# Kernel tuning notes

Measured on AMD Instinct MI355X. Metric: run time of the kernel, lower is better.

## Reference

```python
"""One inference step of a 1-layer hybrid decoder trunk with parallel head groups (Hymba-style).

Each layer computes:
  h = RMSNorm(x)
  p = h @ w_in                      # one combined projection, columns split among head groups
  group A (4 heads): GLA gated linear attention with a low-rank data-dependent gate
  group B (4 heads): HGRN2 gated linear recurrence with state expansion and a learned lower bound
  x = x + concat(o_A, o_B) @ w_o    # one output projection
  x = x + SwiGLU(RMSNorm(x))
followed by a final RMSNorm.

Both mixers are evaluated with the same chunkwise form, where chunks only group positions:
each token reads the state updated by itself and every earlier token, exactly as in the
per-token recurrence S_t = diag(a_t) S_{t-1} + k_t v_t^T, o_t = S_t^T q_t.

Inputs:
  x_prompt   (BATCH, SEQ, D_MODEL)         new sequences, positions 0..SEQ-1, zero initial state
  x_sample   (DEC_BATCH, DEC_SEQ, D_MODEL) new tokens at positions PAST_LEN..PAST_LEN+DEC_SEQ-1
  state_gla  (DEPTH, DEC_BATCH, H_A, DK_A, DV_A)  GLA recurrent state after PAST_LEN tokens
  state_hgrn (DEPTH, DEC_BATCH, H_B, DK_B, DV_B)  HGRN2 recurrent state after PAST_LEN tokens
  weights (leading DEPTH axis where per layer).

Outputs (tuple):
  y_prompt             (BATCH, SEQ, D_MODEL)
  y_sample             (DEC_BATCH, DEC_SEQ, D_MODEL)
  new_state_gla_prompt  (DEPTH, BATCH, H_A, DK_A, DV_A)
  new_state_hgrn_prompt (DEPTH, BATCH, H_B, DK_B, DV_B)
  new_state_gla_sample  (DEPTH, DEC_BATCH, H_A, DK_A, DV_A)
  new_state_hgrn_sample (DEPTH, DEC_BATCH, H_B, DK_B, DV_B)
"""
import jax, jax.numpy as jnp
from jax import lax

D_MODEL = 1024
BATCH = 8
SEQ = 2048
DEPTH = 1
DEC_BATCH = 128
DEC_SEQ = 8

H_A = 4
DK_A = D_MODEL // 16
DV_A = D_MODEL // 8
GATE_RANK = 16
GATE_NORM = 16.0
H_B = 4
DK_B = D_MODEL // 8
DV_B = D_MODEL // 8
D_FF = -(-8 * D_MODEL // (3 * 256)) * 256
CHUNK = 32
EPS = 1e-6
SPLIT_SIZES = (H_A * DK_A, H_A * DK_A, H_A * DV_A, H_A * DV_A, GATE_RANK,
               H_B * DK_B, H_B * DK_B, H_B * DV_B, H_B * DV_B)
D_IN = sum(SPLIT_SIZES)


def rmsnorm(x, g):
    xf = x.astype(jnp.float32)
    y = xf * lax.rsqrt(jnp.mean(xf * xf, axis=-1, keepdims=True) + EPS) * g.astype(jnp.float32)
    return y.astype(x.dtype)


def head_rmsnorm(o, g):
    return o * lax.rsqrt(jnp.mean(o * o, axis=-1, keepdims=True) + EPS) * g.astype(jnp.float32)


def chunk_gated_linear(q, k, v, log_a, s0):
    """S_t = diag(exp(log_a_t)) S_{t-1} + k_t v_t^T ; o_t = S_t^T q_t (inclusive of t).
    q, k, log_a: (B, T, H, K); v: (B, T, H, V); s0: (B, H, K, V). Returns o (B,T,H,V), S_T."""
    B, T, H, K = q.shape
    n = -(-T // CHUNK)
    pad = n * CHUNK - T
    f32 = jnp.float32
    q, k, v, log_a = (t.astype(f32) for t in (q, k, v, log_a))
    if pad:
        pw = ((0, 0), (0, pad), (0, 0), (0, 0))
        q, k, v, log_a = (jnp.pad(t, pw) for t in (q, k, v, log_a))

    def to_chunks(t):
        return t.reshape(B, n, CHUNK, H, t.shape[-1]).transpose(1, 0, 3, 2, 4)

    qc, kc, vc = to_chunks(q), to_chunks(k), to_chunks(v)
    bc = jnp.cumsum(to_chunks(log_a), axis=3)
    mask = jnp.tril(jnp.ones((CHUNK, CHUNK), dtype=bool))

    def step(S, xs):
        qi, ki, vi, bi = xs
        q_in = qi * jnp.exp(bi)
        k_in = ki * jnp.exp(-bi)
        att = jnp.where(mask, jnp.einsum('bhtk,bhsk->bhts', q_in, k_in), 0.0)
        o = jnp.einsum('bhtk,bhkv->bhtv', q_in, S) + jnp.einsum('bhts,bhsv->bhtv', att, vi)
        b_last = bi[:, :, -1:, :]
        S = jnp.exp(b_last[:, :, 0, :])[..., None] * S + jnp.einsum(
            'bhsk,bhsv->bhkv', ki * jnp.exp(b_last - bi), vi)
        return S, o

    S, o = lax.scan(step, s0.astype(f32), (qc, kc, vc, bc))
    o = o.transpose(1, 0, 3, 2, 4).reshape(B, n * CHUNK, H, -1)[:, :T]
    return o, S


def mixer(h, s_gla, s_hgrn, w_in, w_a2, b_a, lb, onorm_a, onorm_b, w_o):
    B, T, _ = h.shape
    idx, acc = [], 0
    for s in SPLIT_SIZES[:-1]:
        acc += s
        idx.append(acc)
    p = h @ w_in
    qa, ka, va, ga, lra, qb, fb, ib, gb = jnp.split(p.astype(jnp.float32), idx, axis=-1)

    qa = qa.reshape(B, T, H_A, DK_A) * (DK_A ** -0.5)
    ka = ka.reshape(B, T, H_A, DK_A)
    va = va.reshape(B, T, H_A, DV_A)
    log_alpha = jax.nn.log_sigmoid(lra @ w_a2.astype(jnp.float32) + b_a.astype(jnp.float32)) / GATE_NORM
    log_alpha = log_alpha.reshape(B, T, H_A, DK_A)
    oa, sa = chunk_gated_linear(qa, ka, va, log_alpha, s_gla)
    oa = head_rmsnorm(oa, onorm_a) * jax.nn.silu(ga.reshape(B, T, H_A, DV_A))

    qb = jax.nn.silu(qb.reshape(B, T, H_B, DK_B))
    f = lb + (1.0 - lb) * jax.nn.sigmoid(fb.reshape(B, T, H_B, DK_B))
    kb = 1.0 - f
    ib = ib.reshape(B, T, H_B, DV_B)
    ob, sb = chunk_gated_linear(qb, kb, ib, jnp.log(f), s_hgrn)
    ob = head_rmsnorm(ob, onorm_b) * jax.nn.silu(gb.reshape(B, T, H_B, DV_B))

    o = jnp.concatenate([oa.reshape(B, T, H_A * DV_A), ob.reshape(B, T, H_B * DV_B)], axis=-1)
    return o.astype(h.dtype) @ w_o, sa, sb


def swiglu(h, w1, w3, w2):
    return (jax.nn.silu(h @ w1) * (h @ w3)) @ w2


def trunk(x, s_gla, s_hgrn, norm_mix, w_in, w_a2, b_a, lb_all, onorm_a, onorm_b, w_o,
          norm_ffn, w1, w3, w2, norm_final):
    sa_list, sb_list = [], []
    for l in range(DEPTH):
        lb = lb_all[l].reshape(H_B, DK_B)
        m, sa, sb = mixer(rmsnorm(x, norm_mix[l]), s_gla[l], s_hgrn[l], w_in[l], w_a2[l], b_a[l],
                          lb, onorm_a[l], onorm_b[l], w_o[l])
        x = x + m
        x = x + swiglu(rmsnorm(x, norm_ffn[l]), w1[l], w3[l], w2[l])
        sa_list.append(sa)
        sb_list.append(sb)
    return rmsnorm(x, norm_final), jnp.stack(sa_list), jnp.stack(sb_list)


def setup_inputs(seed: int = 0) -> dict:
    key = jax.random.key(seed)
    ks = jax.random.split(key, 20)
    f32 = jnp.float32
    nrm = lambda k, shape, s: jax.random.normal(k, shape, f32) * s
    return {
        "x_prompt": nrm(ks[0], (BATCH, SEQ, D_MODEL), 1.0),
        "x_sample": nrm(ks[1], (DEC_BATCH, DEC_SEQ, D_MODEL), 1.0),
        "state_gla": nrm(ks[2], (DEPTH, DEC_BATCH, H_A, DK_A, DV_A), 2.0),
        "state_hgrn": nrm(ks[3], (DEPTH, DEC_BATCH, H_B, DK_B, DV_B), 0.5),
        "norm_mix": 1.0 + nrm(ks[4], (DEPTH, D_MODEL), 0.02),
        "w_in": nrm(ks[5], (DEPTH, D_MODEL, D_IN), D_MODEL ** -0.5),
        "w_a2": nrm(ks[6], (DEPTH, GATE_RANK, H_A * DK_A), GATE_RANK ** -0.5),
        "b_a": nrm(ks[7], (DEPTH, H_A * DK_A), 0.01),
        "lb_param": nrm(ks[8], (DEPTH + 1, H_B * DK_B), 1.0),
        "onorm_a": 1.0 + nrm(ks[9], (DEPTH, DV_A), 0.02),
        "onorm_b": 1.0 + nrm(ks[10], (DEPTH, DV_B), 0.02),
        "w_o": nrm(ks[11], (DEPTH, D_MODEL, D_MODEL), D_MODEL ** -0.5),
        "norm_ffn": 1.0 + nrm(ks[12], (DEPTH, D_MODEL), 0.02),
        "w1": nrm(ks[13], (DEPTH, D_MODEL, D_FF), D_MODEL ** -0.5),
        "w3": nrm(ks[14], (DEPTH, D_MODEL, D_FF), D_MODEL ** -0.5),
        "w2": nrm(ks[15], (DEPTH, D_FF, D_MODEL), D_FF ** -0.5),
        "norm_final": 1.0 + nrm(ks[16], (D_MODEL,), 0.02),
    }


def reference(x_prompt, x_sample, state_gla, state_hgrn, norm_mix, w_in, w_a2, b_a, lb_param,
              onorm_a, onorm_b, w_o, norm_ffn, w1, w3, w2, norm_final):
    lb_all = jnp.cumsum(jax.nn.softmax(lb_param.astype(jnp.float32), axis=0), axis=0)
    zeros_a = jnp.zeros((DEPTH, BATCH, H_A, DK_A, DV_A), jnp.float32)
    zeros_b = jnp.zeros((DEPTH, BATCH, H_B, DK_B, DV_B), jnp.float32)
    weights = (norm_mix, w_in, w_a2, b_a, lb_all, onorm_a, onorm_b, w_o, norm_ffn, w1, w3, w2, norm_final)
    y_prompt, sa_p, sb_p = trunk(x_prompt, zeros_a, zeros_b, *weights)
    y_sample, sa_s, sb_s = trunk(x_sample, state_gla, state_hgrn, *weights)
    return (y_prompt, y_sample, sa_p, sb_p, sa_s, sb_s)
```

## Files before the change

### kernel.hip

```cpp
#include <hip/hip_runtime.h>
#include <hip/hip_cooperative_groups.h>
#include <cstdio>
#include <cstdint>
namespace cg = cooperative_groups;
namespace pg8 {
#define PG8_LAS __attribute__((address_space(3)))
typedef unsigned short bf16_t;
typedef short bf16x8 __attribute__((ext_vector_type(8)));
typedef float f32x4 __attribute__((ext_vector_type(4)));
typedef unsigned u32x4 __attribute__((ext_vector_type(4)));
constexpr int BM = 256, BK = 64, HALF = 128, HTB = HALF * BK * 2  , STAGE_BYTES = 8 * HTB, NXCD = 8, WGM = 8;

__host__ __device__ __forceinline__ int lds_byte(int r, int c) { const int st = (r >> 4) * 2 + (c >> 5), rr = r & 15, cc = c & 31, ob = rr * 64 + cc * 2; return st * 1024 + (ob ^ (((ob >> 9) & 1) << 5)); }
__host__ __device__ __forceinline__ void stage_rc(int b, int& R, int& C) { const int st = b / 1024, sb = b % 1024, swz = sb ^ (((sb >> 9) & 1) << 5); R = (st >> 1) * 16 + swz / 64; C = (st & 1) * 32 + (swz % 64) / 2; }
__host__ __device__ __forceinline__ int perm32(int rho) { const int n = rho >> 4, i = rho & 15; return 8 * (i >> 2) + 4 * n + (i & 3); }

struct Unit { int pm, pn, k0, nk; };
struct Gemm { const bf16_t* A; const bf16_t* Bt; int M, N, K; };

struct StaticOrder {
    int nM, nN, nwg, G, c, nkt;
    __host__ __device__ void init(int M, int N, int G_, int c_, int K_) { nM = M / BM; nN = N / BM; nwg = nM * nN; G = G_; c = c_; nkt = K_ / BK; }
    __host__ __device__ bool next(int i, Unit& u) const { return at((long)i * G + c, u); }
    __host__ __device__ bool at(long L, Unit& u) const {
// ... 112 lines not shown
        }
        if constexpr (ALIGN_EPI) { if (wr == 0) PG8_BAR; }
        if constexpr (!Epi::AFTER_DRAIN) { E(acc, cur, wr, wc, fr, fq); S.done(cur); }
        if (!has_next) break;
#pragma unroll
        for (int a = 0; a < 2; ++a)
#pragma unroll
            for (int b = 0; b < 2; ++b)
#pragma unroll
                for (int m = 0; m < 4; ++m)
#pragma unroll
                    for (int n = 0; n < 2; ++n) acc[a][b][m][n] = (f32x4){0.f, 0.f, 0.f, 0.f};
        cur = nxt; cA = nA; cB = nB; ++ui;
        if constexpr (ALIGN_EPI) { if (wr == 1) PG8_BAR; }
    }
    PG8_WAIT_V(0);
    if constexpr (!ALIGN_EPI) { if (wr == 0) PG8_BAR; }
    PG8_BAR;
    if constexpr (Epi::AFTER_DRAIN) { E.fused(acc, cur, wr, wc, fr, fq, lds, wid, lane); S.done(cur); }
#undef PG8_SA
#undef PG8_SB
#undef PG8_STAGE
#undef PG8_LDA
#undef PG8_LDB
#undef PG8_MMA
#undef PG8_WAIT_V
#undef PG8_WAIT_L
#undef PG8_BAR
#undef PG8_SCHED
}
}

#ifndef MK_N_LAUNCHES
#define MK_N_LAUNCHES 1
#endif
#ifndef REP_MASK
#define REP_MASK 0
#endif
#define LAS __attribute__((address_space(3)))
using pg8::bf16_t; using pg8::bf16x8; using pg8::f32x4; using pg8::u32x4;
typedef float f32x16 __attribute__((ext_vector_type(16)));
typedef __bf16 bf16x2_t __attribute__((ext_vector_type(2)));
typedef float f32x2_t __attribute__((ext_vector_type(2)));
typedef unsigned u32x2 __attribute__((ext_vector_type(2)));

constexpr int NWAVES = 8, NTHR = 512;
constexpr int D = 1024, MP = 16384, MS = 1024, M = MP + MS, NIN = 3840, PLD = 3584, FF = 2816, NUP = 2 * FF;
constexpr float EPS = 1e-6f;
constexpr size_t MiB = 1u << 20;
constexpr size_t WS_BAR = 26 * MiB + 768 * 1024, WS_WIN = 0, WS_WO = 8 * MiB, WS_W13 = 10 * MiB, WS_W2 = 21 * MiB, WS_RSTD1 = 27 * MiB, WS_SSQ2 = 28 * MiB, WS_LRA = 32 * MiB, WS_DCH = 34 * MiB,
                 WS_KDTS = 37 * MiB, WS_XB = 45 * MiB, WS_FB = 79 * MiB, WS_P = 113 * MiB, WS_END = 233 * MiB;
static_assert(WS_P + (size_t)(M + 32) * PLD * 2 <= WS_END && WS_XB + (size_t)M * D * 2 <= WS_FB && WS_FB + (size_t)M * 512 * 4 <= WS_P, "ws map");
constexpr size_t OUT_Y = 0, OUT_SAP = 17825792, OUT_SBP = 18087936, OUT_SAS = 18612224, OUT_SBS = 22806528;
constexpr int LDS_BYTES = 152576;

__device__ __forceinline__ unsigned pk_bf16(float lo, float hi) { f32x2_t v = {lo, hi}; bf16x2_t b = __builtin_convertvector(v, bf16x2_t); return __builtin_bit_cast(unsigned, b); }
__device__ __forceinline__ float bf_lo(unsigned u) { return __uint_as_float(u << 16); }
__device__ __forceinline__ float bf_hi(unsigned u) { return __uint_as_float(u & 0xffff0000u); }
__device__ __forceinline__ float bf_f(unsigned short u) { return __uint_as_float(((unsigned)u) << 16); }


template <int CTRL, int ROWMASK> __device__ __forceinline__ float dpp_f(float v) { return __builtin_bit_cast(float, __builtin_amdgcn_update_dpp(0, __builtin_bit_cast(int, v), CTRL, ROWMASK, 0xF, true)); }
__device__ __forceinline__ float row16_sum(float v) { v += dpp_f<0xB1, 0xF>(v); v += dpp_f<0x4E, 0xF>(v); v += dpp_f<0x141, 0xF>(v); v += dpp_f<0x140, 0xF>(v); return v; }
__device__ __forceinline__ float scan32(float a) {
    a += dpp_f<0x111, 0xF>(a); a += dpp_f<0x112, 0xF>(a); a += dpp_f<0x114, 0xF>(a); a += dpp_f<0x118, 0xF>(a); a += dpp_f<0x142, 0xA>(a); return a; }
template <int CTRL, int ROWMASK> __device__ __forceinline__ float dpp_f1(float v) { return __builtin_bit_cast(float, __builtin_amdgcn_update_dpp(0x3f800000, __builtin_bit_cast(int, v), CTRL, ROWMASK, 0xF, false)); }
__device__ __forceinline__ float scanmul32(float a) {
    a *= dpp_f1<0x111, 0xF>(a); a *= dpp_f1<0x112, 0xF>(a); a *= dpp_f1<0x114, 0xF>(a); a *= dpp_f1<0x118, 0xF>(a); a *= dpp_f1<0x142, 0xA>(a); return a; }
__device__ __forceinline__ float lane_bcast(float v, int l);
__device__ __forceinline__ float wave_sum(float v) { v = row16_sum(v); return (lane_bcast(v, 0) + lane_bcast(v, 16)) + (lane_bcast(v, 32) + lane_bcast(v, 48)); }
__device__ __forceinline__ float lane_bcast(float v, int l) { return __builtin_bit_cast(float, __builtin_amdgcn_readlane(__builtin_bit_cast(int, v), l)); }
#define LDS_WAIT() asm volatile("s_waitcnt lgkmcnt(0)" ::: "memory")
#define WG_BAR() do { asm volatile("s_waitcnt lgkmcnt(0)" ::: "memory"); __builtin_amdgcn_s_barrier(); asm volatile("" ::: "memory"); } while (0)
#define MFMA32(a, b, c) __builtin_amdgcn_mfma_f32_32x32x16_bf16((a), (b), (c), 0, 0, 0)
#define MFMA16(a, b, c) __builtin_amdgcn_mfma_f32_16x16x32_bf16((a), (b), (c), 0, 0, 0)

struct Ptrs {
    const float* in[17]; float* out;
    bf16_t *WinT, *WoT, *W13T, *W2T, *XB, *P, *KDTS, *OF, *X1B, *HID;
    float *RSTD1, *SSQ2, *LRA, *DCH, *FB, *OY; bf16_t *DUMP, *OX, *OI; float *PART, *PART4, *SSQ3;
};

namespace pg8 {
struct EpiIn {
    static constexpr bool PERM = true, AFTER_DRAIN = false;
    bf16_t* P; float* FB; float* LRA; const float* rstd;
    __device__ __forceinline__ void operator()(const f32x4 (&acc)[2][2][4][2], const Unit& u, int wr, int wc, int fr, int fq) const {
        const int row0 = u.pm * BM + wr * 64 + fr, ct = wc * 32 + 8 * fq;
#pragma unroll
        for (int ai = 0; ai < 2; ++ai)
#pragma unroll
            for (int m = 0; m < 4; ++m) {
                const int row = row0 + ai * HALF + m * 16; const float rs = rstd[row];
#pragma unroll
                for (int bj = 0; bj < 2; ++bj) {
                    const f32x4 v0 = acc[ai][bj][m][0] * rs, v1 = acc[ai][bj][m][1] * rs; const int cl = bj * HALF + ct;
                    if (u.pn == 8 || u.pn == 9) { float* o = FB + (size_t)row * 512 + (u.pn - 8) * BM + cl; *(f32x4*)o = v0; *(f32x4*)(o + 4) = v1; }
                    else if (u.pn == 14) { if (cl < 16) { float* o = LRA + (size_t)row * 16 + cl; *(f32x4*)o = v0; *(f32x4*)(o + 4) = v1; } }
                    else { u32x4 w; w.x = cvt_pk_bf16(v0[0], v0[1]); w.y = cvt_pk_bf16(v0[2], v0[3]); w.z = cvt_pk_bf16(v1[0], v1[1]); w.w = cvt_pk_bf16(v1[2], v1[3]);
                           *(u32x4*)(P + (size_t)row * 3584 + u.pn * BM + cl) = w; }
                }
            }
    }
};
struct EpiRes1 {
    static constexpr bool PERM = true, AFTER_DRAIN = false;
    const float* xp; const float* xs; float* Y; bf16_t* X1B; float* SSQ;
// ... 106 lines not shown
        for (int r = gw; r < I_IN; r += NGW) { const int kb = r / 120, nb = r % 120, n = nb * 32 + l31;
            const int oc = n < 1536 ? n : (n < 3584 ? n + 16 : (n < 3600 ? n - 3584 + 1536 : -1));
            tr_item(oc >= 0 ? c.in[5] + oc : nullptr, 3600, c.in[4], kb * 64, l31, c.WinT, 1024, nb * 32, scr, lane); }
        return;
    }
    for (int it = gw; it < I_O + I_13 + I_2; it += NGW) {
        int r = it;
        if (r < I_O) { const int kb = r / 32, nb = r % 32; tr_item(c.in[11] + nb * 32 + l31, 1024, nullptr, kb * 64, l31, c.WoT, 1024, nb * 32, scr, lane); continue; }
        r -= I_O;
        if (r < I_13) { const int kb = r / 176, nb = r % 176; const bool is3 = l31 >= 16; const int hcol = nb * 16 + (l31 & 15);
            tr_item((is3 ? c.in[14] : c.in[13]) + hcol, 2816, c.in[12], kb * 64, ((l31 & 15) >> 2) * 8 + (is3 ? 4 : 0) + (l31 & 3), c.W13T, 1024, nb * 32, scr, lane); continue; }
        r -= I_13;
        { const int kb = r / 32, nb = r % 32; tr_item(c.in[15] + nb * 32 + l31, 1024, nullptr, kb * 64, l31, c.W2T, 2816, nb * 32, scr, lane); }
    }
}
__device__ __forceinline__ void p0_prologue(const Ptrs& c, LAS unsigned char* lds, int G, int wave, int lane, bool all_weights) {
    LAS float* scr = (LAS float*)(lds + wave * 16384);
    const int gw = blockIdx.x * NWAVES + wave, NGW = G * NWAVES;
    weight_items(c, scr, 0, gw, NGW, lane);
    if (all_weights) weight_items(c, scr, 1, gw, NGW, lane);
    {
        f32x4 v[4], nv[4];
        { const int m0 = gw < M ? gw : M - 1; const float* xr = m0 < MP ? c.in[0] + (size_t)m0 * D : c.in[1] + (size_t)(m0 - MP) * D;
#pragma unroll
          for (int j = 0; j < 4; ++j) v[j] = *(const f32x4*)(xr + 4 * lane + 256 * j); }
        for (int m = gw; m < M; m += NGW) {
            { const int mn = m + NGW < M ? m + NGW : m; const float* xr = mn < MP ? c.in[0] + (size_t)mn * D : c.in[1] + (size_t)(mn - MP) * D;
#pragma unroll
              for (int j = 0; j < 4; ++j) nv[j] = *(const f32x4*)(xr + 4 * lane + 256 * j); }
            float s = 0.f;
#pragma unroll
            for (int j = 0; j < 4; ++j) s += (v[j][0] * v[j][0] + v[j][1] * v[j][1]) + (v[j][2] * v[j][2] + v[j][3] * v[j][3]);
            s = wave_sum(s);
#pragma unroll
            for (int j = 0; j < 4; ++j) { u32x2 w; w.x = pk_bf16(v[j][0], v[j][1]); w.y = pk_bf16(v[j][2], v[j][3]); *(u32x2*)(c.XB + (size_t)m * D + 4 * lane + 256 * j) = w; }
            if (lane == 0) c.RSTD1[m] = 1.0f / sqrtf(s * (1.0f / D) + EPS);
#pragma unroll
            for (int j = 0; j < 4; ++j) v[j] = nv[j];
        }
    }
}

__device__ __forceinline__ int crow(int i, int h) { return (i & 3) + 8 * (i >> 2) + 4 * h; }
template <int K, bool GLA, bool ALLV>
__device__ __forceinline__ void pre_item(const Ptrs& c, int row0, int ntok, int hh, int item, bf16_t* kdt_base, int kdt_stride,
                                         const LAS float* wa2_l, const LAS float* ba_l, const LAS float* lb_l, LAS unsigned char* vt, int lane, bool dry) {
    const int r = lane & 31, kg = lane >> 5;
    const bool valid = ALLV || r < ntok;
    const int row = row0 + (valid ? r : 0), nt1 = ntok - 1;
    constexpr int NJ = K / 16;
    const int qcol0 = GLA ? hh * 64 : 1536 + hh * 128, kcol0 = 256 + hh * 64, vcol0 = GLA ? 512 + hh * 128 : 2560 + hh * 128, ocol0 = (GLA ? hh : 4 + hh) * 128;
    bf16_t* Prow = c.P + (size_t)row * PLD;
    LAS unsigned char* kt = vt + 8192;
    float lra[16];
    {
        u32x4 vreg[8];
#pragma unroll
        for (int i = 0; i < 8; ++i) { const int p = lane + 64 * i, vr = (p >> 4) < nt1 ? (p >> 4) : nt1; vreg[i] = *(const u32x4*)(c.P + (size_t)(row0 + vr) * PLD + vcol0 + (p & 15) * 8); }
        if constexpr (GLA) {
#pragma unroll
            for (int i = 0; i < 4; ++i) { const f32x4 t = *(const f32x4*)(c.LRA + (size_t)row * 16 + 4 * i); lra[4 * i] = t[0]; lra[4 * i + 1] = t[1]; lra[4 * i + 2] = t[2]; lra[4 * i + 3] = t[3]; }
        }
#pragma unroll
        for (int i = 0; i < 8; ++i) { const int p = lane + 64 * i; *(LAS u32x4*)(vt + (p >> 4) * 256 + (p & 15) * 16) = vreg[i]; }
    }
    const bf16_t* qptr = Prow + qcol0 + 8 * kg;
    const bf16_t* kptr = Prow + kcol0 + 8 * kg;
    const float* fptr = c.FB + (size_t)row * 512 + hh * 128 + 8 * kg;
    u32x4 qn = *(const u32x4*)qptr, kn = {0u, 0u, 0u, 0u}; f32x4 fn0 = {0.f, 0.f, 0.f, 0.f}, fn1 = fn0;
    if constexpr (GLA) kn = *(const u32x4*)kptr; else { fn0 = *(const f32x4*)fptr; fn1 = *(const f32x4*)(fptr + 4); }
    f32x16 att;
#pragma unroll
    for (int i = 0; i < 16; ++i) att[i] = 0.f;
    float* dch = c.DCH + (size_t)item * 128;
#pragma unroll 1
    for (int j = 0; j < NJ; ++j) {
        const int cl = 16 * j + 8 * kg;
        const u32x4 qr = qn, kr = kn; const f32x4 f0 = fn0, f1 = fn1;
        { const int jn = j + 1 < NJ ? j + 1 : j;
          qn = *(const u32x4*)(qptr + 16 * jn);
          if constexpr (GLA) kn = *(const u32x4*)(kptr + 16 * jn); else { fn0 = *(const f32x4*)(fptr + 16 * jn); fn1 = *(const f32x4*)(fptr + 16 * jn + 4); } }
        float la[8], kv[8], qv[8];
        if constexpr (GLA) {
            const LAS float* wl = wa2_l + hh * 64 + cl;
            f32x4 a0 = *(const LAS f32x4*)(ba_l + hh * 64 + cl), a1 = *(const LAS f32x4*)(ba_l + hh * 64 + cl + 4);
#pragma unroll
            for (int rr = 0; rr < 16; ++rr) { const f32x4 w0 = *(const LAS f32x4*)(wl + rr * 256), w1 = *(const LAS f32x4*)(wl + rr * 256 + 4); a0 += w0 * lra[rr]; a1 += w1 * lra[rr]; }
#pragma unroll
            for (int e = 0; e < 8; ++e) { const float x = e < 4 ? a0[e & 3] : a1[e & 3]; la[e] = (fminf(x, 0.f) - __logf(1.0f + __expf(-fabsf(x)))) * 0.0625f; }
            kv[0] = bf_lo(kr.x); kv[1] = bf_hi(kr.x); kv[2] = bf_lo(kr.y); kv[3] = bf_hi(kr.y); kv[4] = bf_lo(kr.z); kv[5] = bf_hi(kr.z); kv[6] = bf_lo(kr.w); kv[7] = bf_hi(kr.w);
        } else {
            const f32x4 l0 = *(const LAS f32x4*)(lb_l + hh * 128 + cl), l1 = *(const LAS f32x4*)(lb_l + hh * 128 + cl + 4);
#pragma unroll
            for (int e = 0; e < 8; ++e) {
                const float x = e < 4 ? f0[e & 3] : f1[e & 3], lb = e < 4 ? l0[e & 3] : l1[e & 3];
                const float ex = __expf(-fabsf(x)), inv = __builtin_amdgcn_rcpf(1.0f + ex);
                const float sg = x >= 0.f ? inv : ex * inv, ng = x >= 0.f ? ex * inv : inv;
                la[e] = lb + (1.0f - lb) * sg; kv[e] = (1.0f - lb) * ng;
            }
        }
        qv[0] = bf_lo(qr.x); qv[1] = bf_hi(qr.x); qv[2] = bf_lo(qr.y); qv[3] = bf_hi(qr.y); qv[4] = bf_lo(qr.z); qv[5] = bf_hi(qr.z); qv[6] = bf_lo(qr.w); qv[7] = bf_hi(qr.w);
        float qi[8], ki[8], kd[8], eb[8];
#pragma unroll
        for (int e = 0; e < 8; ++e) {
            float q = GLA ? qv[e] * 0.125f : qv[e] * __builtin_amdgcn_rcpf(1.0f + __expf(-qv[e]));
            float k = kv[e], a = la[e];
            if (!ALLV) { if (!valid) { q = 0.f; k = 0.f; a = GLA ? 0.f : 1.f; } }
            float ea;
            if constexpr (GLA) { a = fmaxf(scan32(a), -80.f); ea = __expf(a); } else ea = fmaxf(scanmul32(a), 1e-35f);
            const float ia = __builtin_amdgcn_rcpf(ea);
            const float e31 = lane_bcast(ea, 31), e63 = lane_bcast(ea, 63);
            eb[e] = kg ? e63 : e31;
            qi[e] = q * ea; ki[e] = k * ia; kd[e] = ki[e] * eb[e];
        }
        u32x4 qp, kp;
        qp.x = pk_bf16(qi[0], qi[1]); qp.y = pk_bf16(qi[2], qi[3]); qp.z = pk_bf16(qi[4], qi[5]); qp.w = pk_bf16(qi[6], qi[7]);
        kp.x = pk_bf16(ki[0], ki[1]); kp.y = pk_bf16(ki[2], ki[3]); kp.z = pk_bf16(ki[4], ki[5]); kp.w = pk_bf16(ki[6], ki[7]);
        att = MFMA32(__builtin_bit_cast(bf16x8, kp), __builtin_bit_cast(bf16x8, qp), att);
        if (valid) *(u32x4*)(Prow + qcol0 + cl) = dry ? qr : qp;
#pragma unroll
        for (int e = 0; e < 8; e += 2) {
            const unsigned pkd = pk_bf16(kd[e], kd[e + 1]);
            *(LAS unsigned short*)(kt + (cl + e) * 64 + r * 2) = (unsigned short)(pkd & 0xffffu);
            *(LAS unsigned short*)(kt + (cl + e + 1) * 64 + r * 2) = (unsigned short)(pkd >> 16);
        }
        if (r == 0) { f32x4 d0 = {eb[0], eb[1], eb[2], eb[3]}, d1 = {eb[4], eb[5], eb[6], eb[7]}; *(f32x4*)(dch + cl) = d0; *(f32x4*)(dch + cl + 4) = d1; }
    }
#pragma unroll
    for (int i = 0; i < K / 16; ++i) {
        const int p = lane + 64 * i, L = p * 8;
        *(u32x4*)(kdt_base + (size_t)(L / K) * kdt_stride + (L % K)) = *(const LAS u32x4*)(kt + p * 16);
    }
#pragma unroll
    for (int i = 0; i < 16; ++i) if (crow(i, kg) > r) att[i] = 0.f;
    u32x4 pa0, pa1;
    pa0.x = pk_bf16(att[0], att[1]); pa0.y = pk_bf16(att[2], att[3]); pa0.z = pk_bf16(att[4], att[5]); pa0.w = pk_bf16(att[6], att[7]);
    pa1.x = pk_bf16(att[8], att[9]); pa1.y = pk_bf16(att[10], att[11]); pa1.z = pk_bf16(att[12], att[13]); pa1.w = pk_bf16(att[14], att[15]);
#pragma unroll 1
    for (int vb = 0; vb < 4; ++vb) {
        unsigned short vs[16];
#pragma unroll
        for (int i = 0; i < 16; ++i) vs[i] = *(const LAS unsigned short*)(vt + crow(i, kg) * 256 + (vb * 32 + r) * 2);
        u32x4 b0, b1;
        b0.x = vs[0] | ((unsigned)vs[1] << 16); b0.y = vs[2] | ((unsigned)vs[3] << 16); b0.z = vs[4] | ((unsigned)vs[5] << 16); b0.w = vs[6] | ((unsigned)vs[7] << 16);
        b1.x = vs[8] | ((unsigned)vs[9] << 16); b1.y = vs[10] | ((unsigned)vs[11] << 16); b1.z = vs[12] | ((unsigned)vs[13] << 16); b1.w = vs[14] | ((unsigned)vs[15] << 16);
        f32x16 o;
#pragma unroll
        for (int i = 0; i < 16; ++i) o[i] = 0.f;
        o = MFMA32(__builtin_bit_cast(bf16x8, pa0), __builtin_bit_cast(bf16x8, b0), o);
        o = MFMA32(__builtin_bit_cast(bf16x8, pa1), __builtin_bit_cast(bf16x8, b1), o);
#pragma unroll
        for (int i = 0; i < 16; ++i) *(LAS unsigned short*)(kt + crow(i, kg) * 256 + (vb * 32 + r) * 2) = (unsigned short)(pk_bf16(o[i], 0.f) & 0xffffu);
    }
#pragma unroll
    for (int i = 0; i < 8; ++i) {
        const int p = lane + 64 * i, t = p >> 4;
        if (t < ntok) *(u32x4*)(c.OI + (size_t)(row0 + t) * 1024 + ocol0 + (p & 15) * 8) = *(const LAS u32x4*)(kt + p * 16);
    }
}
__device__ __forceinline__ void p2_prepass(const Ptrs& c, LAS unsigned char* lds, int G, int tid, int wave, int lane, bool dry) {
    LAS float* wa2_l = (LAS float*)lds; LAS float* ba_l = wa2_l + 4096; LAS float* lb_l = ba_l + 256;
    for (int i = tid; i < 4096; i += NTHR) wa2_l[i] = c.in[6][i];
    if (tid < 256) ba_l[tid] = c.in[7][tid];
    { const float p0 = c.in[8][tid], p1 = c.in[8][512 + tid]; lb_l[tid] = 1.0f / (1.0f + __expf(p1 - p0)); }
    WG_BAR();
    const int gw = blockIdx.x * NWAVES + wave, NGW = G * NWAVES;
    for (int it = gw; it < 4096 + 1024; it += NGW) {
        int row0, ntok, h; bf16_t* kdt; int kst;
        if (it < 4096) { h = it & 7; const int ch = (it >> 3) & 63, b = it >> 9; row0 = b * 2048 + ch * 32; ntok = 32; kst = PLD;
                         kdt = c.P + (size_t)row0 * PLD + (h < 4 ? 256 + h * 64 : 2048 + (h - 4) * 128); }
        else { const int j = it - 4096; h = j & 7; row0 = MP + (j >> 3) * 8; ntok = 8; kst = h < 4 ? 64 : 128; kdt = c.KDTS + (size_t)j * 4096; }
        if (dry) { kst = h < 4 ? 64 : 128; kdt = (bf16_t*)((unsigned char*)c.DUMP + 203 * MiB) + (size_t)(it & 2047) * 4096; }
        if (it < 4096) { if (h < 4) pre_item<64, true, true>(c, row0, ntok, h, it, kdt, kst, wa2_l, ba_l, lb_l, lds + 20480 + wave * 16384, lane, dry);
                         else pre_item<128, false, true>(c, row0, ntok, h - 4, it, kdt, kst, wa2_l, ba_l, lb_l, lds + 20480 + wave * 16384, lane, dry); }
        else { if (h < 4) pre_item<64, true, false>(c, row0, ntok, h, it, kdt, kst, wa2_l, ba_l, lb_l, lds + 20480 + wave * 16384, lane, dry);
               else pre_item<128, false, false>(c, row0, ntok, h - 4, it, kdt, kst, wa2_l, ba_l, lb_l, lds + 20480 + wave * 16384, lane, dry); }
    }
    if (G >= 256 && blockIdx.x >= 128) weight_items(c, (LAS float*)(lds + 20480 + wave * 16384), 1, (blockIdx.x - 128) * NWAVES + wave, (G - 128) * NWAVES, lane);
}

template <int K>
__device__ __forceinline__ void seq_item(const Ptrs& c, LAS unsigned char* lds, int row0, int nch, int ntok, int h8, int colbase, int ncw, const float* S0, float* Sout,
                                         const bf16_t* kdt0, int kdt_rstride, size_t kdt_cstep, const float* dch0, size_t dch_cstep, int tid, int wave, int lane) {
    constexpr int QROW = 2 * K + 16, VROW = 272;
    constexpr int KOFF = 8704, DOFF = 18944, VOFF = 19456, BUFB = 28160, NMB = K / 16, NPC = 4 * K;
    const int n = lane & 15, q = lane >> 4, col = colbase + 16 * (wave < ncw ? wave : 0) + n;
    const bool cw = wave < ncw;
    const bool gla = h8 < 4; const int hh = h8 & 3;
    const int qcol0 = gla ? hh * 64 : 1536 + hh * 128, vcol0 = gla ? 512 + hh * 128 : 2560 + hh * 128, ocol = h8 * 128 + col;
    f32x4 S[NMB];
#pragma unroll
    for (int mb = 0; mb < NMB; ++mb)
#pragma unroll
        for (int i = 0; i < 4; ++i) S[mb][i] = (S0 && cw) ? S0[(size_t)(16 * mb + 4 * q + i) * 128 + col] : 0.f;
    const int nt1 = ntok - 1;
    const int pq = tid % NPC, prow_q = pq / (K / 8), pc8 = pq % (K / 8), prq = prow_q < nt1 ? prow_q : nt1;
    const int vrow = tid >> 4, vc8 = tid & 15, vr = vrow < nt1 ? vrow : nt1;
    const int dpi = tid % (K / 4);
    const bf16_t* gq = c.P + (size_t)(row0 + prq) * PLD + qcol0 + pc8 * 8;
    const bf16_t* gk = kdt0 + (size_t)prow_q * kdt_rstride + pc8 * 8;
    const float* gd = dch0 + dpi * 4;
    const bf16_t* gvp = c.P + (size_t)(row0 + vr) * PLD + vcol0 + vc8 * 8;
    struct Stage { u32x4 q, k, v; f32x4 d; };
    const int nch1 = nch - 1;
#define SEQ_LOAD(R, cc) do { const int c_ = (cc) < nch1 ? (cc) : nch1; const size_t ro_ = (size_t)c_ * 32; \
        R.q = *(const u32x4*)(gq + ro_ * PLD); R.k = *(const u32x4*)(gk + (size_t)c_ * kdt_cstep); R.d = *(const f32x4*)(gd + (size_t)c_ * dch_cstep); \
        R.v = *(const u32x4*)(gvp + ro_ * PLD); } while (0)
#define SEQ_STORE(R, buf) do { LAS unsigned char* B_ = lds + (buf) * BUFB; \
        *(LAS u32x4*)(B_ + prow_q * QROW + pc8 * 16) = R.q; *(LAS u32x4*)(B_ + KOFF + (pq >> 2) * 80 + (pq & 3) * 16) = R.k; *(LAS f32x4*)(B_ + DOFF + dpi * 16) = R.d; \
        *(LAS u32x4*)(B_ + VOFF + vrow * VROW + vc8 * 16) = R.v; } while (0)
#define SEQ_ITER(ci, buf, RST) do { \
        const LAS unsigned char* B = lds + (buf) * BUFB; \
        if (cw) { \
        f32x4 o[2] = {{0.f, 0.f, 0.f, 0.f}, {0.f, 0.f, 0.f, 0.f}}; \
        _Pragma("unroll") for (int js = 0; js < K / 32; ++js) { \
            u32x4 sb; sb.x = pk_bf16(S[2 * js][0], S[2 * js][1]); sb.y = pk_bf16(S[2 * js][2], S[2 * js][3]); sb.z = pk_bf16(S[2 * js + 1][0], S[2 * js + 1][1]); sb.w = pk_bf16(S[2 * js + 1][2], S[2 * js + 1][3]); \
            _Pragma("unroll") for (int mb2 = 0; mb2 < 2; ++mb2) { \
                const LAS unsigned char* qp = B + (16 * mb2 + n) * QROW + (32 * js + 4 * q) * 2; \
                const u32x2 lo = *(const LAS u32x2*)qp, hi = *(const LAS u32x2*)(qp + 32); \
                u32x4 qa; qa.x = lo.x; qa.y = lo.y; qa.z = hi.x; qa.w = hi.y; \
                o[mb2] = MFMA16(__builtin_bit_cast(bf16x8, qa), __builtin_bit_cast(bf16x8, sb), o[mb2]); } } \
        { unsigned short vs[8]; \
            _Pragma("unroll") for (int j = 0; j < 8; ++j) vs[j] = *(const LAS unsigned short*)(B + VOFF + (8 * q + j) * VROW + col * 2); \
            u32x4 vb; vb.x = vs[0] | ((unsigned)vs[1] << 16); vb.y = vs[2] | ((unsigned)vs[3] << 16); vb.z = vs[4] | ((unsigned)vs[5] << 16); vb.w = vs[6] | ((unsigned)vs[7] << 16); \
            _Pragma("unroll") for (int mb = 0; mb < NMB; ++mb) { \
                const u32x4 ka = *(const LAS u32x4*)(B + KOFF + (16 * mb + n) * 80 + q * 16); \
                const f32x4 dv = *(const LAS f32x4*)(B + DOFF + (16 * mb + 4 * q) * 4); \
                S[mb] = S[mb] * dv; \
                S[mb] = MFMA16(__builtin_bit_cast(bf16x8, ka), __builtin_bit_cast(bf16x8, vb), S[mb]); } } \
        bf16_t* ob = c.OX + (size_t)(row0 + 32 * (ci)) * 1024 + ocol; \
        _Pragma("unroll") for (int x = 0; x < 8; x += 2) { \
// ... 158 lines not shown
#pragma unroll
        for (int ai = 0; ai < 2; ++ai)
#pragma unroll
            for (int m = 0; m < 4; ++m) {
                const int row = row0 + ai * HALF + m * 16; const float* yr = Y + (size_t)row * 1024; float ss = 0.f;
#pragma unroll
                for (int bj = 0; bj < 2; ++bj) {
                    const int col = ct + bj * HALF;
                    acc[ai][bj][m][0] += *(const f32x4*)(yr + col); acc[ai][bj][m][1] += *(const f32x4*)(yr + col + 4);
                    const f32x4 v0 = acc[ai][bj][m][0], v1 = acc[ai][bj][m][1];
                    ss += (v0[0] * v0[0] + v0[1] * v0[1]) + (v0[2] * v0[2] + v0[3] * v0[3]) + (v1[0] * v1[0] + v1[1] * v1[1]) + (v1[2] * v1[2] + v1[3] * v1[3]);
                }
                ss += __shfl_xor(ss, 16); ss += __shfl_xor(ss, 32);
                if (fq == 0) SSQ[(size_t)row * 16 + u.pn * 4 + wc] = ss;
            }
        xcd_barrier(xb);
#pragma unroll
        for (int ai = 0; ai < 2; ++ai)
#pragma unroll
            for (int m = 0; m < 4; ++m) {
                const int row = row0 + ai * HALF + m * 16; float* yr = Y + (size_t)row * 1024;
                const f32x4* sp = (const f32x4*)(SSQ + (size_t)row * 16);
                const f32x4 s0 = sp[0], s1 = sp[1], s2 = sp[2], s3 = sp[3];
                const float tot = ((s0[0] + s0[1]) + (s0[2] + s0[3])) + ((s1[0] + s1[1]) + (s1[2] + s1[3])) + ((s2[0] + s2[1]) + (s2[2] + s2[3])) + ((s3[0] + s3[1]) + (s3[2] + s3[3]));
                const float rs = __builtin_amdgcn_rsqf(tot * (1.0f / 1024.0f) + EPS);
#pragma unroll
                for (int bj = 0; bj < 2; ++bj) {
                    const int col = ct + bj * HALF;
                    *(f32x4*)(yr + col) = acc[ai][bj][m][0] * rs * *(const f32x4*)(gfin + col); *(f32x4*)(yr + col + 4) = acc[ai][bj][m][1] * rs * *(const f32x4*)(gfin + col + 4);
                }
            }
    }
};

struct Args { const float* in[17]; float* out; unsigned char* ws; int ph_lo, ph_hi, aux, pad; };
constexpr int NPHASE = 9;
__device__ __forceinline__ void fill_ptrs(Ptrs& c, const Args& args) {
#pragma unroll
    for (int i = 0; i < 17; ++i) c.in[i] = args.in[i];
    c.out = args.out;
    unsigned char* ws = args.ws;
    c.WinT = (bf16_t*)(ws + WS_WIN); c.WoT = (bf16_t*)(ws + WS_WO); c.W13T = (bf16_t*)(ws + WS_W13); c.W2T = (bf16_t*)(ws + WS_W2);
    c.XB = (bf16_t*)(ws + WS_XB); c.OF = (bf16_t*)(ws + WS_XB); c.P = (bf16_t*)(ws + WS_P); c.HID = (bf16_t*)(ws + WS_P); c.KDTS = (bf16_t*)(ws + WS_KDTS);
    c.X1B = (bf16_t*)(ws + WS_FB); c.FB = (float*)(ws + WS_FB);
    c.RSTD1 = (float*)(ws + WS_RSTD1); c.SSQ2 = (float*)(ws + WS_SSQ2); c.LRA = (float*)(ws + WS_LRA); c.DCH = (float*)(ws + WS_DCH); c.OY = args.out + OUT_Y; c.DUMP = (bf16_t*)(ws + 30 * MiB); c.OX = (bf16_t*)(ws + WS_FB); c.OI = (bf16_t*)(ws + WS_XB); c.PART = (float*)(ws + 208 * MiB); c.PART4 = (float*)(ws + WS_P); c.SSQ3 = (float*)(ws + 30 * MiB + 65536);
}

__global__ void __launch_bounds__(NTHR, 2) hymba_fwd(Args args) {
    extern __shared__ __attribute__((aligned(16))) unsigned char lds_raw[];
    LAS unsigned char* lds = (LAS unsigned char*)lds_raw;
    const int tid = threadIdx.x, lane = tid & 63, wave = __builtin_amdgcn_readfirstlane(tid >> 6), G = gridDim.x;
    unsigned char* ws = args.ws;
    const int lo = args.ph_lo, hi = args.ph_hi;
    volatile LAS unsigned* xst = (volatile LAS unsigned*)(lds + 152064);
    if (tid == 0) { xst[0] = 0u; xst[1] = 0u; }
    __syncthreads();
    XcdBarrier xbar; xbar.bar = (unsigned*)(ws + WS_BAR); xbar.x = 0; xbar.st = xst;
    if (hi - lo > 1) xbar = xcd_barrier_post((unsigned*)(ws + WS_BAR), xst);
#define IN(k) (lo <= (k) && (k) < hi)
#define SEAM(k) do { if (IN(k) && IN((k) + 1)) { if (args.pad != 0) cg::this_grid().sync(); else xcd_barrier(xbar); } } while (0)
    if (IN(0)) { Ptrs c; fill_ptrs(c, args); p0_prologue(c, lds, G, wave, lane, G < 256); }
    SEAM(0);
    if (IN(1)) { Ptrs c; fill_ptrs(c, args);
        pg8::Gemm g{c.XB, c.WinT, M, NIN, D}; pg8::StaticOrder S; S.init(M, NIN, G, (int)blockIdx.x, D);
        pg8::EpiIn E{c.P, c.FB, c.LRA, c.RSTD1};
        pg8::gemm_phase<pg8::EpiIn, pg8::StaticOrder, true, true>(lds, g, S, E);
    }
    SEAM(1);
    if (IN(2)) { Ptrs c; fill_ptrs(c, args); p2_prepass(c, lds, G, tid, wave, lane, args.aux != 0); }
    SEAM(2);
    if (IN(3)) { Ptrs c; fill_ptrs(c, args);
        const int wg = blockIdx.x;
        if (G >= 256) {
            if (wg < 128) seq_dispatch(c, lds, wg, tid, wave, lane);
            else for (int j = wg - 128; j < 1024; j += G - 128) seq_dispatch(c, lds, 128 + j, tid, wave, lane);
        }
        else for (int it = wg; it < 128 + 1024; it += G) seq_dispatch(c, lds, it, tid, wave, lane);
    }
    SEAM(3);
    if (IN(4)) { Ptrs c; fill_ptrs(c, args); p3b_finalize(c, G, wave, lane); }
    SEAM(4);
    if (IN(5)) { Ptrs c; fill_ptrs(c, args);
        pg8::Gemm g{c.OF, c.WoT, M, D, D};
        { pg8::StaticOrder S; S.init(MP, D, G, (int)blockIdx.x, D); pg8::EpiRes1 E{c.in[0], c.in[1], c.OY, c.X1B, c.SSQ2};
          pg8::gemm_phase<pg8::EpiRes1, pg8::StaticOrder, true, true>(lds, g, S, E); }
        { pg8::TailOrder S{G, (int)blockIdx.x, 8, D / 64, MP / 256, 4, 16}; pg8::EpiPart E{c.PART4, MP, 1.f};
          pg8::gemm_phase<pg8::EpiPart, pg8::TailOrder, true, true>(lds, g, S, E); }
        if (hi - lo > 1) xcd_barrier(xbar);
        {
            const int gw = blockIdx.x * NWAVES + wave, NGW = G * NWAVES;
            for (int r = gw; r < MS; r += NGW) {
                const int m = MP + r; f32x4 v[4]; float ss = 0.f;
#pragma unroll
                for (int j = 0; j < 4; ++j) v[j] = *(const f32x4*)(c.in[1] + (size_t)r * D + 4 * lane + 256 * j);
#pragma unroll 1
                for (int ks = 0; ks < 8; ++ks)
#pragma unroll
                    for (int j = 0; j < 4; ++j) v[j] += *(const f32x4*)(c.PART4 + ((size_t)ks * 1024 + r) * 1024 + 4 * lane + 256 * j);
#pragma unroll
                for (int j = 0; j < 4; ++j) {
                    *(f32x4*)(c.OY + (size_t)m * D + 4 * lane + 256 * j) = v[j];
                    u32x2 w; w.x = pk_bf16(v[j][0], v[j][1]); w.y = pk_bf16(v[j][2], v[j][3]); *(u32x2*)(c.X1B + (size_t)m * D + 4 * lane + 256 * j) = w;
                    ss += (v[j][0] * v[j][0] + v[j][1] * v[j][1]) + (v[j][2] * v[j][2] + v[j][3] * v[j][3]);
                }
                ss = wave_sum(ss);
                if (lane < 16) c.SSQ2[(size_t)m * 16 + lane] = lane == 0 ? ss : 0.f;
            }
        }
    }
    SEAM(5);
    if (IN(6)) { Ptrs c; fill_ptrs(c, args);
        pg8::Gemm g{c.X1B, c.W13T, M, NUP, D}; pg8::StaticOrder S; S.init(M, NUP, G, (int)blockIdx.x, D);
        pg8::EpiSwiglu E{c.HID, c.SSQ2};
        pg8::gemm_phase<pg8::EpiSwiglu, pg8::StaticOrder, true, true>(lds, g, S, E);
// ... 74 lines not shown
```

Before: 826.6 us.

## Restructure chunk prepass: batch transcendental ops, stage q/decay in LDS, rebalance work

The per-chunk prepass now computes gates, activations and DPP scans as batched loops across the 8 elements, which exposes more independent instructions to hide latency. Scaled q and the decay vector are staged in LDS and written to global memory with coalesced vector stores after the loop, replacing scattered per-lane stores. The V tile load is moved after the loop so it overlaps the store phase. When the grid is 256 workgroups, decode items are spread so four waves per block each take one item while the other four do the weight items. This rebalancing raises per-wave LDS use and changes the prologue condition.

Result: no change. 818.0 us (-1.0%).

```diff
diff --git a/kernel.hip b/kernel.hip
--- a/kernel.hip
+++ b/kernel.hip
@@ -188,7 +188,7 @@
                  WS_KDTS = 37 * MiB, WS_XB = 45 * MiB, WS_FB = 79 * MiB, WS_P = 113 * MiB, WS_END = 233 * MiB;
 static_assert(WS_P + (size_t)(M + 32) * PLD * 2 <= WS_END && WS_XB + (size_t)M * D * 2 <= WS_FB && WS_FB + (size_t)M * 512 * 4 <= WS_P, "ws map");
 constexpr size_t OUT_Y = 0, OUT_SAP = 17825792, OUT_SBP = 18087936, OUT_SAS = 18612224, OUT_SBS = 22806528;
-constexpr int LDS_BYTES = 152576;
+constexpr int LDS_BYTES = 160768;
 
 __device__ __forceinline__ unsigned pk_bf16(float lo, float hi) { f32x2_t v = {lo, hi}; bf16x2_t b = __builtin_convertvector(v, bf16x2_t); return __builtin_bit_cast(unsigned, b); }
 __device__ __forceinline__ float bf_lo(unsigned u) { return __uint_as_float(u << 16); }
@@ -401,17 +401,11 @@
     const int qcol0 = GLA ? hh * 64 : 1536 + hh * 128, kcol0 = 256 + hh * 64, vcol0 = GLA ? 512 + hh * 128 : 2560 + hh * 128, ocol0 = (GLA ? hh : 4 + hh) * 128;
     bf16_t* Prow = c.P + (size_t)row * PLD;
     LAS unsigned char* kt = vt + 8192;
+    LAS unsigned char* dl = vt + 16384;
     float lra[16];
-    {
-        u32x4 vreg[8];
-#pragma unroll
-        for (int i = 0; i < 8; ++i) { const int p = lane + 64 * i, vr = (p >> 4) < nt1 ? (p >> 4) : nt1; vreg[i] = *(const u32x4*)(c.P + (size_t)(row0 + vr) * PLD + vcol0 + (p & 15) * 8); }
-        if constexpr (GLA) {
-#pragma unroll
-            for (int i = 0; i < 4; ++i) { const f32x4 t = *(const f32x4*)(c.LRA + (size_t)row * 16 + 4 * i); lra[4 * i] = t[0]; lra[4 * i + 1] = t[1]; lra[4 * i + 2] = t[2]; lra[4 * i + 3] = t[3]; }
-        }
-#pragma unroll
-        for (int i = 0; i < 8; ++i) { const int p = lane + 64 * i; *(LAS u32x4*)(vt + (p >> 4) * 256 + (p & 15) * 16) = vreg[i]; }
+    if constexpr (GLA) {
+#pragma unroll
+        for (int i = 0; i < 4; ++i) { const f32x4 t = *(const f32x4*)(c.LRA + (size_t)row * 16 + 4 * i); lra[4 * i] = t[0]; lra[4 * i + 1] = t[1]; lra[4 * i + 2] = t[2]; lra[4 * i + 3] = t[3]; }
     }
     const bf16_t* qptr = Prow + qcol0 + 8 * kg;
     const bf16_t* kptr = Prow + kcol0 + 8 * kg;
@@ -434,52 +428,111 @@
             const LAS float* wl = wa2_l + hh * 64 + cl;
             f32x4 a0 = *(const LAS f32x4*)(ba_l + hh * 64 + cl), a1 = *(const LAS f32x4*)(ba_l + hh * 64 + cl + 4);
 #pragma unroll
-            for (int rr = 0; rr < 16; ++rr) { const f32x4 w0 = *(const LAS f32x4*)(wl + rr * 256), w1 = *(const LAS f32x4*)(wl + rr * 256 + 4); a0 += w0 * lra[rr]; a1 += w1 * lra[rr]; }
-#pragma unroll
-            for (int e = 0; e < 8; ++e) { const float x = e < 4 ? a0[e & 3] : a1[e & 3]; la[e] = (fminf(x, 0.f) - __logf(1.0f + __expf(-fabsf(x)))) * 0.0625f; }
+            for (int rb = 0; rb < 16; rb += 4) {
+                f32x4 w[8];
+#pragma unroll
+                for (int rr = 0; rr < 4; ++rr) { w[2 * rr] = *(const LAS f32x4*)(wl + (rb + rr) * 256); w[2 * rr + 1] = *(const LAS f32x4*)(wl + (rb + rr) * 256 + 4); }
+#pragma unroll
+                for (int rr = 0; rr < 4; ++rr) { a0 += w[2 * rr] * lra[rb + rr]; a1 += w[2 * rr + 1] * lra[rb + rr]; }
+            }
+            float x[8], t[8];
+#pragma unroll
+            for (int e = 0; e < 8; ++e) x[e] = e < 4 ? a0[e & 3] : a1[e & 3];
+#pragma unroll
+            for (int e = 0; e < 8; ++e) t[e] = __expf(-fabsf(x[e]));
+#pragma unroll
+            for (int e = 0; e < 8; ++e) t[e] = __logf(1.0f + t[e]);
+#pragma unroll
+            for (int e = 0; e < 8; ++e) la[e] = (fminf(x[e], 0.f) - t[e]) * 0.0625f;
             kv[0] = bf_lo(kr.x); kv[1] = bf_hi(kr.x); kv[2] = bf_lo(kr.y); kv[3] = bf_hi(kr.y); kv[4] = bf_lo(kr.z); kv[5] = bf_hi(kr.z); kv[6] = bf_lo(kr.w); kv[7] = bf_hi(kr.w);
         } else {
             const f32x4 l0 = *(const LAS f32x4*)(lb_l + hh * 128 + cl), l1 = *(const LAS f32x4*)(lb_l + hh * 128 + cl + 4);
-#pragma unroll
-            for (int e = 0; e < 8; ++e) {
-                const float x = e < 4 ? f0[e & 3] : f1[e & 3], lb = e < 4 ? l0[e & 3] : l1[e & 3];
-                const float ex = __expf(-fabsf(x)), inv = __builtin_amdgcn_rcpf(1.0f + ex);
-                const float sg = x >= 0.f ? inv : ex * inv, ng = x >= 0.f ? ex * inv : inv;
-                la[e] = lb + (1.0f - lb) * sg; kv[e] = (1.0f - lb) * ng;
-            }
+            float x[8], lbv[8], ex[8], inv[8];
+#pragma unroll
+            for (int e = 0; e < 8; ++e) { x[e] = e < 4 ? f0[e & 3] : f1[e & 3]; lbv[e] = e < 4 ? l0[e & 3] : l1[e & 3]; }
+#pragma unroll
+            for (int e = 0; e < 8; ++e) ex[e] = __expf(-fabsf(x[e]));
+#pragma unroll
+            for (int e = 0; e < 8; ++e) inv[e] = __builtin_amdgcn_rcpf(1.0f + ex[e]);
+#pragma unroll
+            for (int e = 0; e < 8; ++e) { const float ei = ex[e] * inv[e]; const float sg = x[e] >= 0.f ? inv[e] : ei, ng = x[e] >= 0.f ? ei : inv[e];
+                la[e] = lbv[e] + (1.0f - lbv[e]) * sg; kv[e] = (1.0f - lbv[e]) * ng; }
         }
         qv[0] = bf_lo(qr.x); qv[1] = bf_hi(qr.x); qv[2] = bf_lo(qr.y); qv[3] = bf_hi(qr.y); qv[4] = bf_lo(qr.z); qv[5] = bf_hi(qr.z); qv[6] = bf_lo(qr.w); qv[7] = bf_hi(qr.w);
-        float qi[8], ki[8], kd[8], eb[8];
-#pragma unroll
-        for (int e = 0; e < 8; ++e) {
-            float q = GLA ? qv[e] * 0.125f : qv[e] * __builtin_amdgcn_rcpf(1.0f + __expf(-qv[e]));
-            float k = kv[e], a = la[e];
-            if (!ALLV) { if (!valid) { q = 0.f; k = 0.f; a = GLA ? 0.f : 1.f; } }
-            float ea;
-            if constexpr (GLA) { a = fmaxf(scan32(a), -80.f); ea = __expf(a); } else ea = fmaxf(scanmul32(a), 1e-35f);
-            const float ia = __builtin_amdgcn_rcpf(ea);
-            const float e31 = lane_bcast(ea, 31), e63 = lane_bcast(ea, 63);
-            eb[e] = kg ? e63 : e31;
-            qi[e] = q * ea; ki[e] = k * ia; kd[e] = ki[e] * eb[e];
-        }
+        float qi[8], ki[8], kd[8], eb[8], q[8], ea[8], ia[8];
+        if constexpr (GLA) {
+#pragma unroll
+            for (int e = 0; e < 8; ++e) q[e] = qv[e] * 0.125f;
+        } else {
+#pragma unroll
+            for (int e = 0; e < 8; ++e) q[e] = __expf(-qv[e]);
+#pragma unroll
+            for (int e = 0; e < 8; ++e) q[e] = __builtin_amdgcn_rcpf(1.0f + q[e]);
+#pragma unroll
+            for (int e = 0; e < 8; ++e) q[e] *= qv[e];
+        }
+        if (!ALLV) {
+#pragma unroll
+            for (int e = 0; e < 8; ++e) if (!valid) { q[e] = 0.f; kv[e] = 0.f; la[e] = GLA ? 0.f : 1.f; }
+        }
+        if constexpr (GLA) {
+#pragma unroll
+            for (int e = 0; e < 8; ++e) la[e] += dpp_f<0x111, 0xF>(la[e]);
+#pragma unroll
+            for (int e = 0; e < 8; ++e) la[e] += dpp_f<0x112, 0xF>(la[e]);
+#pragma unroll
+            for (int e = 0; e < 8; ++e) la[e] += dpp_f<0x114, 0xF>(la[e]);
+#pragma unroll
+            for (int e = 0; e < 8; ++e) la[e] += dpp_f<0x118, 0xF>(la[e]);
+#pragma unroll
+            for (int e = 0; e < 8; ++e) la[e] += dpp_f<0x142, 0xA>(la[e]);
+#pragma unroll
+            for (int e = 0; e < 8; ++e) ea[e] = __expf(fmaxf(la[e], -80.f));
+        } else {
+#pragma unroll
+            for (int e = 0; e < 8; ++e) la[e] *= dpp_f1<0x111, 0xF>(la[e]);
+#pragma unroll
+            for (int e = 0; e < 8; ++e) la[e] *= dpp_f1<0x112, 0xF>(la[e]);
+#pragma unroll
+            for (int e = 0; e < 8; ++e) la[e] *= dpp_f1<0x114, 0xF>(la[e]);
+#pragma unroll
+            for (int e = 0; e < 8; ++e) la[e] *= dpp_f1<0x118, 0xF>(la[e]);
+#pragma unroll
+            for (int e = 0; e < 8; ++e) la[e] *= dpp_f1<0x142, 0xA>(la[e]);
+#pragma unroll
+            for (int e = 0; e < 8; ++e) ea[e] = fmaxf(la[e], 1e-35f);
+        }
+#pragma unroll
+        for (int e = 0; e < 8; ++e) ia[e] = __builtin_amdgcn_rcpf(ea[e]);
+#pragma unroll
+        for (int e = 0; e < 8; ++e) { const float e31 = lane_bcast(ea[e], 31), e63 = lane_bcast(ea[e], 63); eb[e] = kg ? e63 : e31; }
+#pragma unroll
+        for (int e = 0; e < 8; ++e) { qi[e] = q[e] * ea[e]; ki[e] = kv[e] * ia[e]; kd[e] = ki[e] * eb[e]; }
         u32x4 qp, kp;
         qp.x = pk_bf16(qi[0], qi[1]); qp.y = pk_bf16(qi[2], qi[3]); qp.z = pk_bf16(qi[4], qi[5]); qp.w = pk_bf16(qi[6], qi[7]);
         kp.x = pk_bf16(ki[0], ki[1]); kp.y = pk_bf16(ki[2], ki[3]); kp.z = pk_bf16(ki[4], ki[5]); kp.w = pk_bf16(ki[6], ki[7]);
         att = MFMA32(__builtin_bit_cast(bf16x8, kp), __builtin_bit_cast(bf16x8, qp), att);
-        if (valid) *(u32x4*)(Prow + qcol0 + cl) = dry ? qr : qp;
+        *(LAS u32x4*)(vt + r * (K * 2) + ((((cl >> 3) ^ r) & (K / 8 - 1)) << 4)) = qp;
 #pragma unroll
         for (int e = 0; e < 8; e += 2) {
             const unsigned pkd = pk_bf16(kd[e], kd[e + 1]);
             *(LAS unsigned short*)(kt + (cl + e) * 64 + r * 2) = (unsigned short)(pkd & 0xffffu);
             *(LAS unsigned short*)(kt + (cl + e + 1) * 64 + r * 2) = (unsigned short)(pkd >> 16);
         }
-        if (r == 0) { f32x4 d0 = {eb[0], eb[1], eb[2], eb[3]}, d1 = {eb[4], eb[5], eb[6], eb[7]}; *(f32x4*)(dch + cl) = d0; *(f32x4*)(dch + cl + 4) = d1; }
-    }
+        if (r == 0) { f32x4 d0 = {eb[0], eb[1], eb[2], eb[3]}, d1 = {eb[4], eb[5], eb[6], eb[7]}; *(LAS f32x4*)(dl + cl * 4) = d0; *(LAS f32x4*)(dl + cl * 4 + 16) = d1; }
+    }
+    u32x4 vreg[8];
+#pragma unroll
+    for (int i = 0; i < 8; ++i) { const int p = lane + 64 * i, vr = (p >> 4) < nt1 ? (p >> 4) : nt1; vreg[i] = *(const u32x4*)(c.P + (size_t)(row0 + vr) * PLD + vcol0 + (p & 15) * 8); }
 #pragma unroll
     for (int i = 0; i < K / 16; ++i) {
-        const int p = lane + 64 * i, L = p * 8;
+        const int p = lane + 64 * i, L = p * 8, qr_ = p / (K / 8), qc_ = p % (K / 8);
+        if ((ALLV || qr_ < ntok) && !dry) *(u32x4*)(c.P + (size_t)(row0 + qr_) * PLD + qcol0 + qc_ * 8) = *(const LAS u32x4*)(vt + qr_ * (K * 2) + (((qc_ ^ qr_) & (K / 8 - 1)) << 4));
         *(u32x4*)(kdt_base + (size_t)(L / K) * kdt_stride + (L % K)) = *(const LAS u32x4*)(kt + p * 16);
     }
+    if (lane < K / 4) *(f32x4*)(dch + lane * 4) = *(const LAS f32x4*)(dl + lane * 16);
+#pragma unroll
+    for (int i = 0; i < 8; ++i) { const int p = lane + 64 * i; *(LAS u32x4*)(vt + (p >> 4) * 256 + (p & 15) * 16) = vreg[i]; }
 #pragma unroll
     for (int i = 0; i < 16; ++i) if (crow(i, kg) > r) att[i] = 0.f;
     u32x4 pa0, pa1;
@@ -514,18 +567,22 @@
     { const float p0 = c.in[8][tid], p1 = c.in[8][512 + tid]; lb_l[tid] = 1.0f / (1.0f + __expf(p1 - p0)); }
     WG_BAR();
     const int gw = blockIdx.x * NWAVES + wave, NGW = G * NWAVES;
-    for (int it = gw; it < 4096 + 1024; it += NGW) {
+    const bool bal = (G == 256);
+    const int n_it = bal ? 4096 : 4096 + 1024;
+    for (int it0 = gw; ; it0 += NGW) {
+        int it = it0;
+        if (it0 >= n_it) { if (!bal || wave >= 4 || it0 >= n_it + NGW) break; it = 4096 + blockIdx.x * 4 + wave; }
         int row0, ntok, h; bf16_t* kdt; int kst;
         if (it < 4096) { h = it & 7; const int ch = (it >> 3) & 63, b = it >> 9; row0 = b * 2048 + ch * 32; ntok = 32; kst = PLD;
                          kdt = c.P + (size_t)row0 * PLD + (h < 4 ? 256 + h * 64 : 2048 + (h - 4) * 128); }
         else { const int j = it - 4096; h = j & 7; row0 = MP + (j >> 3) * 8; ntok = 8; kst = h < 4 ? 64 : 128; kdt = c.KDTS + (size_t)j * 4096; }
         if (dry) { kst = h < 4 ? 64 : 128; kdt = (bf16_t*)((unsigned char*)c.DUMP + 203 * MiB) + (size_t)(it & 2047) * 4096; }
-        if (it < 4096) { if (h < 4) pre_item<64, true, true>(c, row0, ntok, h, it, kdt, kst, wa2_l, ba_l, lb_l, lds + 20480 + wave * 16384, lane, dry);
-                         else pre_item<128, false, true>(c, row0, ntok, h - 4, it, kdt, kst, wa2_l, ba_l, lb_l, lds + 20480 + wave * 16384, lane, dry); }
-        else { if (h < 4) pre_item<64, true, false>(c, row0, ntok, h, it, kdt, kst, wa2_l, ba_l, lb_l, lds + 20480 + wave * 16384, lane, dry);
-               else pre_item<128, false, false>(c, row0, ntok, h - 4, it, kdt, kst, wa2_l, ba_l, lb_l, lds + 20480 + wave * 16384, lane, dry); }
-    }
-    if (G >= 256 && blockIdx.x >= 128) weight_items(c, (LAS float*)(lds + 20480 + wave * 16384), 1, (blockIdx.x - 128) * NWAVES + wave, (G - 128) * NWAVES, lane);
+        if (it < 4096) { if (h < 4) pre_item<64, true, true>(c, row0, ntok, h, it, kdt, kst, wa2_l, ba_l, lb_l, lds + 20480 + wave * 16896, lane, dry);
+                         else pre_item<128, false, true>(c, row0, ntok, h - 4, it, kdt, kst, wa2_l, ba_l, lb_l, lds + 20480 + wave * 16896, lane, dry); }
+        else { if (h < 4) pre_item<64, true, false>(c, row0, ntok, h, it, kdt, kst, wa2_l, ba_l, lb_l, lds + 20480 + wave * 16896, lane, dry);
+               else pre_item<128, false, false>(c, row0, ntok, h - 4, it, kdt, kst, wa2_l, ba_l, lb_l, lds + 20480 + wave * 16896, lane, dry); }
+    }
+    if (bal && wave >= 4) weight_items(c, (LAS float*)(lds + 20480 + wave * 16896), 1, blockIdx.x * 4 + wave - 4, G * 4, lane);
 }
 
 template <int K>
@@ -790,14 +847,14 @@
     const int tid = threadIdx.x, lane = tid & 63, wave = __builtin_amdgcn_readfirstlane(tid >> 6), G = gridDim.x;
     unsigned char* ws = args.ws;
     const int lo = args.ph_lo, hi = args.ph_hi;
-    volatile LAS unsigned* xst = (volatile LAS unsigned*)(lds + 152064);
+    volatile LAS unsigned* xst = (volatile LAS unsigned*)(lds + 160256);
     if (tid == 0) { xst[0] = 0u; xst[1] = 0u; }
     __syncthreads();
     XcdBarrier xbar; xbar.bar = (unsigned*)(ws + WS_BAR); xbar.x = 0; xbar.st = xst;
     if (hi - lo > 1) xbar = xcd_barrier_post((unsigned*)(ws + WS_BAR), xst);
 #define IN(k) (lo <= (k) && (k) < hi)
 #define SEAM(k) do { if (IN(k) && IN((k) + 1)) { if (args.pad != 0) cg::this_grid().sync(); else xcd_barrier(xbar); } } while (0)
-    if (IN(0)) { Ptrs c; fill_ptrs(c, args); p0_prologue(c, lds, G, wave, lane, G < 256); }
+    if (IN(0)) { Ptrs c; fill_ptrs(c, args); p0_prologue(c, lds, G, wave, lane, G != 256); }
     SEAM(0);
     if (IN(1)) { Ptrs c; fill_ptrs(c, args);
         pg8::Gemm g{c.XB, c.WinT, M, NIN, D}; pg8::StaticOrder S; S.init(M, NIN, G, (int)blockIdx.x, D);
```
